# Optimization experiments

Hardware: AMD Instinct MI355X
Metric: run time of the kernel (lower is better)

Reference implementation:

```python
"""Hybrid decoder residual block (macaron FFN / parallel gated token mixers / macaron FFN).

Per layer:
  x = x + 1/2 * SwiGLU_1(RMSNorm(x))
  h = RMSNorm(x)
  p = h @ W_in   (single combined projection, columns partitioned among the
                  short-conv channels [B | C | v_c] and the attention heads [q | k | v])
  conv branch : y_c = W_c_out( B * causal_depthwise_conv3( C * v_c ) )
  attn branch : y_a = W_a_out( SWA-GQA with sinks, window 128, QK-RMSNorm, NoPE )
  gates       : [g_c, g_a] = sigmoid(h @ W_g + b_g)   (per-channel, one per branch)
  x = x + W_out( g_c * y_c + g_a * y_a )
  x = x + 1/2 * SwiGLU_2(RMSNorm(x))

Inputs : x (BATCH, SEQ, D_MODEL) float32 plus per-layer weights stacked on a leading DEPTH axis.
Output : (BATCH, SEQ, D_MODEL).
"""
import jax, jax.numpy as jnp
from jax import lax

D_MODEL = 1024
BATCH = 32
SEQ = 2048
DEPTH = 1

CONV_WIDTH = D_MODEL
CONV_K = 3
N_Q_HEADS = 16
N_KV_HEADS = 2
HEAD_DIM = 64
ATTN_WIDTH = N_Q_HEADS * HEAD_DIM
KV_WIDTH = N_KV_HEADS * HEAD_DIM
GROUP = N_Q_HEADS // N_KV_HEADS
WINDOW = 128
BLOCK = 128
PROJ_WIDTH = 3 * CONV_WIDTH + ATTN_WIDTH + 2 * KV_WIDTH
D_FF = 2816
FFN_RESIDUAL = 0.5
N_BRANCHES = 2
EPS = 1e-6
NEG_INF = -1e30


def rms_norm(x, w):
    xf = x.astype(jnp.float32)
    y = xf * lax.rsqrt(jnp.mean(xf * xf, axis=-1, keepdims=True) + EPS)
    return (y * w.astype(jnp.float32)).astype(x.dtype)


def swiglu(x, w_gate, w_up, w_down):
    return (jax.nn.silu(x @ w_gate) * (x @ w_up)) @ w_down


def causal_depthwise_conv(z, w):
    S = z.shape[1]
    zp = jnp.pad(z, ((0, 0), (CONV_K - 1, 0), (0, 0)))
    y = zp[:, 0:S] * w[0]
    for k in range(1, CONV_K):
        y = y + zp[:, k:k + S] * w[k]
    return y


def sliding_window_attention(q, k, v, sinks):
    B, S = q.shape[0], q.shape[1]
    nb = S // BLOCK
    qb = q.reshape(B, nb, BLOCK, N_KV_HEADS, GROUP, HEAD_DIM)
    pad = jnp.zeros((B, BLOCK, N_KV_HEADS, HEAD_DIM), k.dtype)
    kp = jnp.concatenate([pad, k], axis=1).reshape(B, nb + 1, BLOCK, N_KV_HEADS, HEAD_DIM)
    vp = jnp.concatenate([pad, v], axis=1).reshape(B, nb + 1, BLOCK, N_KV_HEADS, HEAD_DIM)
    kb = jnp.concatenate([kp[:, :-1], kp[:, 1:]], axis=2)
    vb = jnp.concatenate([vp[:, :-1], vp[:, 1:]], axis=2)
    scale = HEAD_DIM ** -0.5
    scores = jnp.einsum('bnqhgd,bnkhd->bnhgqk', qb, kb).astype(jnp.float32) * scale
    qpos = jnp.arange(BLOCK)[:, None] + BLOCK
    kpos = jnp.arange(2 * BLOCK)[None, :]
    band = (kpos <= qpos) & (qpos - kpos < WINDOW)
    not_pad = (jnp.arange(nb)[:, None, None] > 0) | (kpos[None] >= BLOCK)
    mask = band[None] & not_pad
    scores = jnp.where(mask[None, :, None, None], scores, NEG_INF)
    sink = sinks.astype(jnp.float32).reshape(N_KV_HEADS, GROUP)[None, None, :, :, None, None]
    sink = jnp.broadcast_to(sink, scores.shape[:-1] + (1,))
    probs = jax.nn.softmax(jnp.concatenate([scores, sink], axis=-1), axis=-1)[..., :-1]
    out = jnp.einsum('bnhgqk,bnkhd->bnqhgd', probs.astype(v.dtype), vb)
    return out.reshape(B, S, ATTN_WIDTH)


def setup_inputs(seed: int = 0) -> dict:
    key = jax.random.key(seed)
    ks = jax.random.split(key, 24)
    L, D = DEPTH, D_MODEL

    def w(k, shape, fan_in):
        return jax.random.normal(k, shape, jnp.float32) * fan_in ** -0.5

    def gain(k, shape):
        return 1.0 + 0.05 * jax.random.normal(k, shape, jnp.float32)

    return {
        "x": jax.random.normal(ks[0], (BATCH, SEQ, D), jnp.float32),
        "ffn1_norm": gain(ks[1], (L, D)),
        "ffn1_w_gate": w(ks[2], (L, D, D_FF), D),
        "ffn1_w_up": w(ks[3], (L, D, D_FF), D),
        "ffn1_w_down": w(ks[4], (L, D_FF, D), D_FF),
        "mix_norm": gain(ks[5], (L, D)),
        "w_in": w(ks[6], (L, D, PROJ_WIDTH), D),
        "conv_w": w(ks[7], (L, CONV_K, CONV_WIDTH), CONV_K),
        "q_norm": gain(ks[8], (L, HEAD_DIM)),
        "k_norm": gain(ks[9], (L, HEAD_DIM)),
        "sinks": 0.5 * jax.random.normal(ks[10], (L, N_Q_HEADS), jnp.float32),
        "w_conv_out": w(ks[11], (L, CONV_WIDTH, D), CONV_WIDTH),
        "w_attn_out": w(ks[12], (L, ATTN_WIDTH, D), ATTN_WIDTH),
        "w_branch_gate": w(ks[13], (L, D, N_BRANCHES * D), D),
        "b_branch_gate": 0.02 * jax.random.normal(ks[14], (L, N_BRANCHES * D), jnp.float32),
        "w_out": w(ks[15], (L, D, D), D),
        "ffn2_norm": gain(ks[16], (L, D)),
        "ffn2_w_gate": w(ks[17], (L, D, D_FF), D),
        "ffn2_w_up": w(ks[18], (L, D, D_FF), D),
        "ffn2_w_down": w(ks[19], (L, D_FF, D), D_FF),
    }


def reference(x, ffn1_norm, ffn1_w_gate, ffn1_w_up, ffn1_w_down, mix_norm, w_in, conv_w,
              q_norm, k_norm, sinks, w_conv_out, w_attn_out, w_branch_gate, b_branch_gate,
              w_out, ffn2_norm, ffn2_w_gate, ffn2_w_up, ffn2_w_down):
    B, S = x.shape[0], x.shape[1]
    for l in range(DEPTH):
        x = x + FFN_RESIDUAL * swiglu(rms_norm(x, ffn1_norm[l]), ffn1_w_gate[l], ffn1_w_up[l], ffn1_w_down[l])

        h = rms_norm(x, mix_norm[l])
        p = h @ w_in[l]
        c0 = 3 * CONV_WIDTH
        gb, gc, vc = jnp.split(p[..., :c0], 3, axis=-1)
        q = p[..., c0:c0 + ATTN_WIDTH].reshape(B, S, N_Q_HEADS, HEAD_DIM)
        k = p[..., c0 + ATTN_WIDTH:c0 + ATTN_WIDTH + KV_WIDTH].reshape(B, S, N_KV_HEADS, HEAD_DIM)
        v = p[..., c0 + ATTN_WIDTH + KV_WIDTH:].reshape(B, S, N_KV_HEADS, HEAD_DIM)

        y_conv = (gb * causal_depthwise_conv(gc * vc, conv_w[l])) @ w_conv_out[l]

        q = rms_norm(q, q_norm[l])
        k = rms_norm(k, k_norm[l])
        y_attn = sliding_window_attention(q, k, v, sinks[l]) @ w_attn_out[l]

        g = jax.nn.sigmoid(h @ w_branch_gate[l] + b_branch_gate[l]).reshape(B, S, N_BRANCHES, D_MODEL)
        merged = g[:, :, 0] * y_conv + g[:, :, 1] * y_attn
        x = x + merged @ w_out[l]

        x = x + FFN_RESIDUAL * swiglu(rms_norm(x, ffn2_norm[l]), ffn2_w_gate[l], ffn2_w_up[l], ffn2_w_down[l])
    return x
```

## Files before the change

kernel.hip:

```cpp
#include <hip/hip_runtime.h>
#include <hip/hip_cooperative_groups.h>
#include <cstdio>
#include <cstdint>
namespace cg = cooperative_groups;

#ifndef MK_N_LAUNCHES
#define MK_N_LAUNCHES 1
#endif

#define LAS __attribute__((address_space(3)))
typedef unsigned short bf16_t;
typedef short bf16x8 __attribute__((ext_vector_type(8)));
typedef float f32x4 __attribute__((ext_vector_type(4)));
typedef float f32x16 __attribute__((ext_vector_type(16)));
typedef unsigned u32x4 __attribute__((ext_vector_type(4)));
typedef unsigned u32x2 __attribute__((ext_vector_type(2)));
typedef float f32x2_t __attribute__((ext_vector_type(2)));
typedef __bf16 bf16x2_t __attribute__((ext_vector_type(2)));

constexpr int M = 65536, D = 1024, FF = 2816, SEQ = 2048;
constexpr int NP = 6400;
constexpr int PC_C = 0, PC_VC = 1024, PC_B = 2048, PC_Q = 3072, PC_K = 4096, PC_V = 4224, PC_GC = 4352, PC_GA = 5376;
constexpr float EPS = 1e-6f;
constexpr float LOG2E = 1.4426950408889634f;

constexpr size_t MiB = 1u << 20;
constexpr size_t WS_W1 = 0;
constexpr size_t WS_W2 = 11 * MiB;
constexpr size_t WS_W3 = 17 * MiB;
constexpr size_t WS_W4 = 30 * MiB;
constexpr size_t WS_W5 = 34 * MiB;
constexpr size_t WS_W6 = 36 * MiB;
constexpr size_t WS_W7 = 47 * MiB;
constexpr size_t WS_PART1 = 53 * MiB;
constexpr size_t WS_PART2 = 57 * MiB;
constexpr size_t WS_BAR = 61 * MiB;
constexpr size_t WS_XN = 64 * MiB;
constexpr size_t WS_P = 192 * MiB;
constexpr size_t WS_X2G = WS_P;
constexpr size_t WS_H = WS_P + 128 * MiB;
constexpr size_t WS_END = WS_P + 800 * MiB;

constexpr int RING_BYTES = 131072;
constexpr int LDS_BYTES = 163840;
constexpr int LDS_RED = RING_BYTES, LDS_BST = RING_BYTES + 4096, LDS_RSTD = RING_BYTES + 4160;

__device__ __forceinline__ unsigned cvtpk(float lo, float hi) { f32x2_t v = {lo, hi}; bf16x2_t b = __builtin_convertvector(v, bf16x2_t); return __builtin_bit_cast(unsigned, b); }
__device__ __forceinline__ float bflo(unsigned w) { return __uint_as_float(w << 16); }
__device__ __forceinline__ float bfhi(unsigned w) { return __uint_as_float(w & 0xffff0000u); }
__device__ __forceinline__ float sigmoidf_(float z) { return __builtin_amdgcn_rcpf(1.f + __expf(-z)); }
__device__ __forceinline__ float rstd_from_parts(const float* p) {
    const f32x4 a = *(const f32x4*)p;
    return rsqrtf(((a.x + a.y) + (a.z + a.w)) * (1.0f / 1024.0f) + EPS);
}

namespace pg8 {
constexpr int BM = 256, BK = 64, HALF = 128, HTB = HALF * BK * 2, STAGE_BYTES = 8 * HTB, NXCD = 8, WGM = 8;
__host__ __device__ __forceinline__ int lds_byte(int r, int c) { const int st = (r >> 4) * 2 + (c >> 5), rr = r & 15, cc = c & 31, ob = rr * 64 + cc * 2; return st * 1024 + (ob ^ (((ob >> 9) & 1) << 5)); }
__host__ __device__ __forceinline__ void stage_rc(int b, int& R, int& C) { const int st = b / 1024, sb = b % 1024, swz = sb ^ (((sb >> 9) & 1) << 5); R = (st >> 1) * 16 + swz / 64; C = (st & 1) * 32 + (swz % 64) / 2; }
__host__ __device__ __forceinline__ int perm32(int rho) { const int n = rho >> 4, i = rho & 15; return 8 * (i >> 2) + 4 * n + (i & 3); }

struct Unit { int pm, pn; };
struct Gemm { const bf16_t* A; const bf16_t* Bt; int lda, N, K; };

struct StaticOrder {
    int nM, nN, nwg, G, c;
    __device__ void init(int Mr, int N, int G_, int c_) { nM = Mr / BM; nN = N / BM; nwg = nM * nN; G = G_; c = c_; }
    __device__ bool next(int i, Unit& u) const {
        const long L = (long)i * G + c; if (L >= nwg) return false;
        int wgid = (int)L; { const int q = nwg / NXCD, r = nwg % NXCD, xcd = wgid % NXCD, off = wgid / NXCD; wgid = (xcd < r ? xcd * (q + 1) : r * (q + 1) + (xcd - r) * q) + off; }
        const int nig = WGM * nN, gid = wgid / nig, fm = gid * WGM, gsz = (nM - fm) < WGM ? (nM - fm) : WGM;
        u.pm = fm + ((wgid % nig) % gsz); u.pn = (wgid % nig) / gsz; return true;
    }
};

typedef f32x4 Acc[2][2][4][2];

struct EpiSwiglu {
    static constexpr bool HAS_MID = false; static constexpr int MID_T = -1;
    bf16_t* H; const LAS float* rtab;
    __device__ __forceinline__ void mid(Acc&, const Unit&, int, int, int, int) const {}
    __device__ __forceinline__ void operator()(const Acc& acc, const Unit& u, int wr, int wc, int fr, int fq, int ui) const {
        const int row0 = u.pm * BM + wr * 64 + fr, col0 = u.pn * HALF + wc * 32 + 8 * fq;
#pragma unroll
        for (int ai = 0; ai < 2; ++ai)
#pragma unroll
            for (int m = 0; m < 4; ++m) {
                const int row = row0 + ai * HALF + m * 16;
                const float rs = rtab ? rtab[ui * 256 + ai * HALF + wr * 64 + m * 16 + fr] : 1.0f;
                float h[8];
#pragma unroll
                for (int n = 0; n < 2; ++n)
#pragma unroll
                    for (int i = 0; i < 4; ++i) { const float g = acc[ai][0][m][n][i] * rs, up = acc[ai][1][m][n][i] * rs; h[4 * n + i] = g * sigmoidf_(g) * up; }
                u32x4 w; w.x = cvtpk(h[0], h[1]); w.y = cvtpk(h[2], h[3]); w.z = cvtpk(h[4], h[5]); w.w = cvtpk(h[6], h[7]);
                *(u32x4*)(H + (size_t)row * FF + col0) = w;
            }
    }
};

template <int MODE> struct EpiResid {
    static constexpr bool HAS_MID = false; static constexpr int MID_T = -1;
    const float* basef; const bf16_t* baseb; float* outf; bf16_t* outb; float alpha; float* part; LAS float* red;
    __device__ __forceinline__ void mid(Acc&, const Unit&, int, int, int, int) const {}
    __device__ __forceinline__ void operator()(const Acc& acc, const Unit& u, int wr, int wc, int fr, int fq, int ui) const {
        const int row0 = u.pm * BM + wr * 64 + fr, col0 = u.pn * BM + wc * 32 + 8 * fq;
#pragma unroll
        for (int ai = 0; ai < 2; ++ai)
#pragma unroll
            for (int m = 0; m < 4; ++m) {
                const int row = row0 + ai * HALF + m * 16; float ss = 0.f;
#pragma unroll
                for (int bj = 0; bj < 2; ++bj) {
                    const size_t off = (size_t)row * D + col0 + bj * HALF;
                    f32x4 b0, b1;
                    if (MODE == 0) { b0 = *(const f32x4*)(basef + off); b1 = *(const f32x4*)(basef + off + 4); }
                    else { const u32x4 w = *(const u32x4*)(baseb + off); b0 = (f32x4){bflo(w.x), bfhi(w.x), bflo(w.y), bfhi(w.y)}; b1 = (f32x4){bflo(w.z), bfhi(w.z), bflo(w.w), bfhi(w.w)}; }
                    const f32x4 v0 = b0 + acc[ai][bj][m][0] * alpha, v1 = b1 + acc[ai][bj][m][1] * alpha;
                    if (MODE == 2) { *(f32x4*)(outf + off) = v0; *(f32x4*)(outf + off + 4) = v1; }
                    else {
                        ss += (v0.x * v0.x + v0.y * v0.y) + (v0.z * v0.z + v0.w * v0.w) + (v1.x * v1.x + v1.y * v1.y) + (v1.z * v1.z + v1.w * v1.w);
                        u32x4 w; w.x = cvtpk(v0.x, v0.y); w.y = cvtpk(v0.z, v0.w); w.z = cvtpk(v1.x, v1.y); w.w = cvtpk(v1.z, v1.w); *(u32x4*)(outb + off) = w;
                    }
                }
                if (MODE != 2) { ss += __shfl_xor(ss, 16); ss += __shfl_xor(ss, 32); if (fq == 0) red[(ai * HALF + wr * 64 + m * 16 + fr) * 4 + wc] = ss; }
            }
        if (MODE != 2) {
            asm volatile("s_waitcnt lgkmcnt(0)" ::: "memory"); __builtin_amdgcn_s_barrier(); asm volatile("" ::: "memory");
            const int t = threadIdx.x;
            if (t < 256) { const f32x4 r = *(const LAS f32x4*)(red + t * 4); part[(size_t)(u.pm * BM + t) * 4 + u.pn] = (r.x + r.y) + (r.z + r.w); }
            asm volatile("s_waitcnt lgkmcnt(0)" ::: "memory"); __builtin_amdgcn_s_barrier(); asm volatile("" ::: "memory");
        }
    }
};

struct EpiProj {
    static constexpr bool HAS_MID = false; static constexpr int MID_T = -1;
    bf16_t* P; const LAS float* rtab; const float* bias;
    __device__ __forceinline__ void mid(Acc&, const Unit&, int, int, int, int) const {}
    __device__ __forceinline__ void operator()(const Acc& acc, const Unit& u, int wr, int wc, int fr, int fq, int ui) const {
        const int row0 = u.pm * BM + wr * 64 + fr, col0 = u.pn * BM + wc * 32 + 8 * fq; const bool gate = u.pn >= 17;
        f32x4 bv[2][2];
#pragma unroll
        for (int bj = 0; bj < 2; ++bj)
#pragma unroll
            for (int n = 0; n < 2; ++n) bv[bj][n] = gate ? *(const f32x4*)(bias + (col0 - PC_GC) + bj * HALF + 4 * n) : (f32x4){0.f, 0.f, 0.f, 0.f};
#pragma unroll
        for (int ai = 0; ai < 2; ++ai)
#pragma unroll
            for (int m = 0; m < 4; ++m) {
                const int row = row0 + ai * HALF + m * 16; const float rs = rtab[ui * 256 + ai * HALF + wr * 64 + m * 16 + fr];
#pragma unroll
                for (int bj = 0; bj < 2; ++bj) {
                    f32x4 v0 = acc[ai][bj][m][0] * rs + bv[bj][0], v1 = acc[ai][bj][m][1] * rs + bv[bj][1];
                    if (gate) { v0.x = sigmoidf_(v0.x); v0.y = sigmoidf_(v0.y); v0.z = sigmoidf_(v0.z); v0.w = sigmoidf_(v0.w); v1.x = sigmoidf_(v1.x); v1.y = sigmoidf_(v1.y); v1.z = sigmoidf_(v1.z); v1.w = sigmoidf_(v1.w); }
                    u32x4 w; w.x = cvtpk(v0.x, v0.y); w.y = cvtpk(v0.z, v0.w); w.z = cvtpk(v1.x, v1.y); w.w = cvtpk(v1.z, v1.w);
                    *(u32x4*)(P + (size_t)row * NP + col0 + bj * HALF) = w;
                }
            }
    }
};

struct EpiMix {
    static constexpr bool HAS_MID = true; static constexpr int MID_T = 16;
    const bf16_t* P; bf16_t* out;
    __device__ __forceinline__ void mid(Acc& acc, const Unit& u, int wr, int wc, int fr, int fq) const {
        int row0 = u.pm * BM + wr * 64 + fr; const int col0 = u.pn * BM + wc * 32 + 8 * fq;
        asm volatile("" : "+v"(row0));
#pragma unroll
        for (int ai = 0; ai < 2; ++ai)
#pragma unroll
            for (int m = 0; m < 4; ++m) {
                const int row = row0 + ai * HALF + m * 16;
#pragma unroll
                for (int bj = 0; bj < 2; ++bj) {
                    const bf16_t* pr = P + (size_t)row * NP + col0 + bj * HALF;
                    const u32x4 gc = *(const u32x4*)(pr + PC_GC), ga = *(const u32x4*)(pr + PC_GA);
                    f32x4 r0, r1;
                    r0.x = bflo(gc.x) * __builtin_amdgcn_rcpf(fmaxf(bflo(ga.x), 1e-30f)); r0.y = bfhi(gc.x) * __builtin_amdgcn_rcpf(fmaxf(bfhi(ga.x), 1e-30f));
                    r0.z = bflo(gc.y) * __builtin_amdgcn_rcpf(fmaxf(bflo(ga.y), 1e-30f)); r0.w = bfhi(gc.y) * __builtin_amdgcn_rcpf(fmaxf(bfhi(ga.y), 1e-30f));
                    r1.x = bflo(gc.z) * __builtin_amdgcn_rcpf(fmaxf(bflo(ga.z), 1e-30f)); r1.y = bfhi(gc.z) * __builtin_amdgcn_rcpf(fmaxf(bfhi(ga.z), 1e-30f));
                    r1.z = bflo(gc.w) * __builtin_amdgcn_rcpf(fmaxf(bflo(ga.w), 1e-30f)); r1.w = bfhi(gc.w) * __builtin_amdgcn_rcpf(fmaxf(bfhi(ga.w), 1e-30f));
                    acc[ai][bj][m][0] *= r0; acc[ai][bj][m][1] *= r1;
                }
                if (m & 1) asm volatile("" ::: "memory");
            }
    }
    __device__ __forceinline__ void operator()(const Acc& acc, const Unit& u, int wr, int wc, int fr, int fq, int ui) const {
        const int row0 = u.pm * BM + wr * 64 + fr, col0 = u.pn * BM + wc * 32 + 8 * fq;
#pragma unroll
        for (int ai = 0; ai < 2; ++ai)
#pragma unroll
            for (int m = 0; m < 4; ++m) {
                const int row = row0 + ai * HALF + m * 16;
#pragma unroll
                for (int bj = 0; bj < 2; ++bj) {
                    const u32x4 ga = *(const u32x4*)(P + (size_t)row * NP + col0 + bj * HALF + PC_GA);
                    f32x4 g0, g1;
                    g0.x = fmaxf(bflo(ga.x), 1e-30f); g0.y = fmaxf(bfhi(ga.x), 1e-30f); g0.z = fmaxf(bflo(ga.y), 1e-30f); g0.w = fmaxf(bfhi(ga.y), 1e-30f);
                    g1.x = fmaxf(bflo(ga.z), 1e-30f); g1.y = fmaxf(bfhi(ga.z), 1e-30f); g1.z = fmaxf(bflo(ga.w), 1e-30f); g1.w = fmaxf(bfhi(ga.w), 1e-30f);
                    const f32x4 v0 = acc[ai][bj][m][0] * g0, v1 = acc[ai][bj][m][1] * g1;
                    u32x4 w; w.x = cvtpk(v0.x, v0.y); w.y = cvtpk(v0.z, v0.w); w.z = cvtpk(v1.x, v1.y); w.w = cvtpk(v1.z, v1.w);
                    *(u32x4*)(out + (size_t)row * D + col0 + bj * HALF) = w;
                }
            }
    }
};

template <class Epi>
__device__ __forceinline__ void gemm_phase(LAS unsigned char* lds, const Gemm g, const StaticOrder& S, const Epi& E) {
    const int tid = threadIdx.x, wid = __builtin_amdgcn_readfirstlane(tid >> 6), lane = tid & 63, wr = wid >> 2, wc = wid & 3, fr = lane & 15, fq = lane >> 4;
    const int K = g.K, nt = K / BK, lda = g.lda;
    unsigned voffA[2], voffB[2];
#pragma unroll
    for (int i = 0; i < 2; ++i) { int R, C; stage_rc(tid * 16 + i * 8192, R, C); const int Rb = (R & ~31) + perm32(R & 31);
        voffA[i] = (unsigned)(R * lda + C) * 2u; voffB[i] = (unsigned)(Rb * K + C) * 2u; }
    const size_t kstep = (size_t)(BK * 2);
    const size_t hstepA = (size_t)HALF * lda * 2, hstepB = (size_t)HALF * K * 2;
    const size_t tstepA = 2 * hstepA, tstepB = 2 * hstepB;
    const unsigned ldsw = (unsigned)wid * 1024u;
    const int aoff = lds_byte(wr * 64 + fr, fq * 8), boff = lds_byte(wc * 32 + fr, fq * 8);
#define PG8_SA(b, h) (((b) * 2 + (h)) * HTB)
#define PG8_SB(b, h) ((4 + (b) * 2 + (h)) * HTB)
#define PG8_STAGE(bufoff, gbase, voff) do { _Pragma("unroll") for (int _i = 0; _i < 2; ++_i) \
        __builtin_amdgcn_global_load_lds((const unsigned*)((const char*)(gbase) + (voff)[_i]), (LAS unsigned*)(lds + (bufoff) + ldsw + _i * 8192), 16, 0, 0); } while (0)
#define PG8_LDA(dst, b, h) do { _Pragma("unroll") for (int m = 0; m < 4; ++m) _Pragma("unroll") for (int k = 0; k < 2; ++k) dst[m][k] = *(const LAS bf16x8*)(lds + PG8_SA(b, h) + aoff + m * 2048 + k * 1024); } while (0)
#define PG8_LDB(dst, b, h) do { _Pragma("unroll") for (int n = 0; n < 2; ++n) _Pragma("unroll") for (int k = 0; k < 2; ++k) dst[n][k] = *(const LAS bf16x8*)(lds + PG8_SB(b, h) + boff + n * 2048 + k * 1024); } while (0)
#define PG8_MMA(ai, bj, At, Bt) do { __builtin_amdgcn_s_setprio(1); _Pragma("unroll") for (int m = 0; m < 4; ++m) _Pragma("unroll") for (int n = 0; n < 2; ++n) _Pragma("unroll") for (int k = 0; k < 2; ++k) \
        acc[ai][bj][m][n] = __builtin_amdgcn_mfma_f32_16x16x32_bf16(Bt[n][k], At[m][k], acc[ai][bj][m][n], 0, 0, 0); __builtin_amdgcn_s_setprio(0); } while (0)
#define PG8_WAIT_V(n) asm volatile("s_waitcnt vmcnt(" #n ")" ::: "memory")
#define PG8_WAIT_L(n) asm volatile("s_waitcnt lgkmcnt(" #n ")" ::: "memory")
#define PG8_BAR __builtin_amdgcn_s_barrier()
#define PG8_SCHED __builtin_amdgcn_sched_barrier(0)
    Unit cur, nxt; int ui = 0;
    if (!S.next(0, cur)) return;
    Acc acc;
#pragma unroll
    for (int a = 0; a < 2; ++a)
#pragma unroll
        for (int b = 0; b < 2; ++b)
#pragma unroll
            for (int m = 0; m < 4; ++m)
#pragma unroll
                for (int n = 0; n < 2; ++n) acc[a][b][m][n] = (f32x4){0.f, 0.f, 0.f, 0.f};
    bf16x8 At[4][2], B0[2][2], B1[2][2];
    const char* cA = (const char*)g.A + (size_t)cur.pm * tstepA; const char* cB = (const char*)g.Bt + (size_t)cur.pn * tstepB;
    PG8_STAGE(PG8_SB(0, 0), cB, voffB); PG8_STAGE(PG8_SB(0, 1), cB + hstepB, voffB); PG8_STAGE(PG8_SA(0, 0), cA, voffA); PG8_STAGE(PG8_SA(0, 1), cA + hstepA, voffA);
    if (wr == 1) PG8_BAR;
    PG8_WAIT_V(2); PG8_BAR;
    PG8_STAGE(PG8_SB(1, 0), cB + kstep, voffB); PG8_STAGE(PG8_SA(1, 0), cA + kstep, voffA); PG8_STAGE(PG8_SB(1, 1), cB + hstepB + kstep, voffB);
    PG8_WAIT_V(6); PG8_BAR;
    for (;;) {
        const bool has_next = S.next(ui + 1, nxt);
        const char* nA = has_next ? (const char*)g.A + (size_t)nxt.pm * tstepA : cA; const char* nB = has_next ? (const char*)g.Bt + (size_t)nxt.pn * tstepB : cB;
        for (int t = 0; t < nt; t += 2) {
            if constexpr (Epi::HAS_MID) { if (t == Epi::MID_T) { E.mid(acc, cur, wr, wc, fr, fq); PG8_SCHED; } }
            const bool last = (t == nt - 2);
            const char* a1 = cA + (size_t)(t + 1) * kstep;
            const char* a2 = last ? nA : cA + (size_t)(t + 2) * kstep; const char* b2 = last ? nB : cB + (size_t)(t + 2) * kstep;
            const char* a3 = a2 + kstep; const char* b3 = b2 + kstep;
            PG8_LDB(B0, 0, 0); PG8_LDB(B1, 0, 1); PG8_SCHED; PG8_LDA(At, 0, 0); PG8_STAGE(PG8_SA(1, 1), a1 + hstepA, voffA);
            PG8_WAIT_V(8); PG8_WAIT_L(0); PG8_BAR; PG8_MMA(0, 0, At, B0); PG8_MMA(0, 1, At, B1); PG8_BAR; PG8_SCHED;
            PG8_LDA(At, 0, 1); PG8_STAGE(PG8_SB(0, 0), b2, voffB); PG8_STAGE(PG8_SB(0, 1), b2 + hstepB, voffB); PG8_STAGE(PG8_SA(0, 0), a2, voffA);
            PG8_WAIT_V(8); PG8_WAIT_L(0); PG8_BAR; PG8_MMA(1, 0, At, B0); PG8_MMA(1, 1, At, B1); PG8_BAR; PG8_SCHED;
            PG8_LDB(B0, 1, 0); PG8_LDB(B1, 1, 1); PG8_SCHED; PG8_LDA(At, 1, 0); PG8_STAGE(PG8_SA(0, 1), a2 + hstepA, voffA);
            PG8_WAIT_V(8); PG8_WAIT_L(0); PG8_BAR; PG8_MMA(0, 0, At, B0); PG8_MMA(0, 1, At, B1); PG8_BAR; PG8_SCHED;
            PG8_LDA(At, 1, 1); PG8_STAGE(PG8_SB(1, 0), b3, voffB); PG8_STAGE(PG8_SB(1, 1), b3 + hstepB, voffB); PG8_STAGE(PG8_SA(1, 0), a3, voffA);
            PG8_WAIT_V(8); PG8_WAIT_L(0); PG8_BAR; PG8_MMA(1, 0, At, B0); PG8_MMA(1, 1, At, B1); PG8_BAR; PG8_SCHED;
// ... 117 lines not shown
            u32x4 o;
            o.x = cvtpk(bflo(qraw[d0].x) * rs * w0.x, bfhi(qraw[d0].x) * rs * w0.y); o.y = cvtpk(bflo(qraw[d0].y) * rs * w0.z, bfhi(qraw[d0].y) * rs * w0.w);
            o.z = cvtpk(bflo(qraw[d0].z) * rs * w1.x, bfhi(qraw[d0].z) * rs * w1.y); o.w = cvtpk(bflo(qraw[d0].w) * rs * w1.z, bfhi(qraw[d0].w) * rs * w1.w);
            qr[d0] = __builtin_bit_cast(bf16x8, o);
        }
        f32x16 S[5];
#pragma unroll
        for (int c = 0; c < 5; ++c) {
            f32x16 p;
#pragma unroll
            for (int r = 0; r < 16; ++r) p[r] = 0.f;
#pragma unroll
            for (int d0 = 0; d0 < 4; ++d0) {
                const bf16x8 kf = *(const LAS bf16x8*)(lds + LDS_K + (32 * (j + c) + r32) * KPB + (16 * d0 + 8 * hi) * 2);
                p = __builtin_amdgcn_mfma_f32_32x32x16_bf16(kf, qr[d0], p, 0, 0, 0);
            }
            S[c] = p;
        }
#pragma unroll
        for (int r = 0; r < 16; ++r) { const int kl = crow(r, hi); if (!(kl > r32)) S[0][r] = NEG; if (!(kl <= r32)) S[4][r] = NEG; }
        if (n == 0) {
#pragma unroll
            for (int c = 0; c < 5; ++c) if (j + c < 4) {
#pragma unroll
                for (int r = 0; r < 16; ++r) S[c][r] = NEG; }
        }
        float mx = sink2;
#pragma unroll
        for (int c = 0; c < 5; ++c)
#pragma unroll
            for (int r = 0; r < 16; ++r) mx = fmaxf(mx, S[c][r]);
        mx = fmaxf(mx, __shfl_xor(mx, 32));
        float l = 0.f;
#pragma unroll
        for (int c = 0; c < 5; ++c)
#pragma unroll
            for (int r = 0; r < 16; ++r) { const float p = __builtin_amdgcn_exp2f(S[c][r] - mx); S[c][r] = p; l += p; }
        l += __shfl_xor(l, 32);
        l += __builtin_amdgcn_exp2f(sink2 - mx);
        f32x16 o0, o1;
#pragma unroll
        for (int r = 0; r < 16; ++r) { o0[r] = 0.f; o1[r] = 0.f; }
#pragma unroll
        for (int c = 0; c < 5; ++c)
#pragma unroll
            for (int s = 0; s < 2; ++s) {
                u32x4 pw; pw.x = cvtpk(S[c][8 * s + 0], S[c][8 * s + 1]); pw.y = cvtpk(S[c][8 * s + 2], S[c][8 * s + 3]); pw.z = cvtpk(S[c][8 * s + 4], S[c][8 * s + 5]); pw.w = cvtpk(S[c][8 * s + 6], S[c][8 * s + 7]);
                const bf16x8 pa = __builtin_bit_cast(bf16x8, pw);
                const int kv0 = 32 * (j + c) + 16 * s + 4 * hi;
                { const LAS unsigned char* va = lds + LDS_V + (r32 * VP + kv0) * 2;
                  const u32x2 lo = *(const LAS u32x2*)va, hh = *(const LAS u32x2*)(va + 16);
                  const u32x4 vb = {lo.x, lo.y, hh.x, hh.y};
                  o0 = __builtin_amdgcn_mfma_f32_32x32x16_bf16(pa, __builtin_bit_cast(bf16x8, vb), o0, 0, 0, 0); }
                { const LAS unsigned char* va = lds + LDS_V + ((32 + r32) * VP + kv0) * 2;
                  const u32x2 lo = *(const LAS u32x2*)va, hh = *(const LAS u32x2*)(va + 16);
                  const u32x4 vb = {lo.x, lo.y, hh.x, hh.y};
                  o1 = __builtin_amdgcn_mfma_f32_32x32x16_bf16(pa, __builtin_bit_cast(bf16x8, vb), o1, 0, 0, 0); }
            }
        if (hi == 0) wsf[r32] = __builtin_amdgcn_rcpf(l);
        asm volatile("s_waitcnt lgkmcnt(0)" ::: "memory");
#pragma unroll
        for (int r = 0; r < 16; ++r) { const int orow = crow(r, hi); const float rl = wsf[orow];
            stg[orow * 64 + r32] = (bf16_t)(cvtpk(o0[r] * rl, 0.f) & 0xffffu); stg[orow * 64 + 32 + r32] = (bf16_t)(cvtpk(o1[r] * rl, 0.f) & 0xffffu); }
        asm volatile("s_waitcnt lgkmcnt(0)" ::: "memory");
#pragma unroll
        for (int i = 0; i < 4; ++i) { const int row = i * 8 + (lane >> 3), ch = lane & 7; const u32x4 v = *(const LAS u32x4*)(stg + row * 64 + ch * 8);
            *(u32x4*)(P + (rowbase + T0 + 32 * j + row) * NP + PC_Q + h * 64 + ch * 8) = v; }
        asm volatile("s_waitcnt lgkmcnt(0)" ::: "memory");
    }
}
}

__device__ __forceinline__ void conv_pass(bf16_t* P, const float* cw, int gtid, int nthreads) {
    for (int it = gtid; it < (M / 16) * 128; it += nthreads) {
        const int c8 = (it & 127) * 8; const size_t r0 = (size_t)(it >> 7) * 16; const int t0 = (int)(r0 & (SEQ - 1));
        float w0[8], w1[8], w2[8], z1[8], z2[8];
        { const f32x4 a = *(const f32x4*)(cw + c8), b = *(const f32x4*)(cw + c8 + 4); w0[0] = a.x; w0[1] = a.y; w0[2] = a.z; w0[3] = a.w; w0[4] = b.x; w0[5] = b.y; w0[6] = b.z; w0[7] = b.w; }
        { const f32x4 a = *(const f32x4*)(cw + D + c8), b = *(const f32x4*)(cw + D + c8 + 4); w1[0] = a.x; w1[1] = a.y; w1[2] = a.z; w1[3] = a.w; w1[4] = b.x; w1[5] = b.y; w1[6] = b.z; w1[7] = b.w; }
        { const f32x4 a = *(const f32x4*)(cw + 2 * D + c8), b = *(const f32x4*)(cw + 2 * D + c8 + 4); w2[0] = a.x; w2[1] = a.y; w2[2] = a.z; w2[3] = a.w; w2[4] = b.x; w2[5] = b.y; w2[6] = b.z; w2[7] = b.w; }
        if (t0 == 0) {
#pragma unroll
            for (int e = 0; e < 8; ++e) { z1[e] = 0.f; z2[e] = 0.f; }
        } else {
            const bf16_t* pa = P + (r0 - 2) * NP + c8; const bf16_t* pb = P + (r0 - 1) * NP + c8;
            const u32x4 ca = *(const u32x4*)(pa + PC_C), va = *(const u32x4*)(pa + PC_VC), cb = *(const u32x4*)(pb + PC_C), vb = *(const u32x4*)(pb + PC_VC);
#pragma unroll
            for (int e = 0; e < 4; ++e) { z2[2 * e] = bflo(ca[e]) * bflo(va[e]); z2[2 * e + 1] = bfhi(ca[e]) * bfhi(va[e]); z1[2 * e] = bflo(cb[e]) * bflo(vb[e]); z1[2 * e + 1] = bfhi(cb[e]) * bfhi(vb[e]); }
        }
#pragma unroll 4
        for (int rr = 0; rr < 16; ++rr) {
            bf16_t* pr = P + (r0 + rr) * NP + c8;
            const u32x4 cc = *(const u32x4*)(pr + PC_C), vv = *(const u32x4*)(pr + PC_VC), bb = *(const u32x4*)(pr + PC_B);
            float z0[8], y[8];
#pragma unroll
            for (int e = 0; e < 4; ++e) { z0[2 * e] = bflo(cc[e]) * bflo(vv[e]); z0[2 * e + 1] = bfhi(cc[e]) * bfhi(vv[e]); }
#pragma unroll
            for (int e = 0; e < 8; ++e) y[e] = w0[e] * z2[e] + w1[e] * z1[e] + w2[e] * z0[e];
            u32x4 o;
#pragma unroll
            for (int e = 0; e < 4; ++e) o[e] = cvtpk(bflo(bb[e]) * y[2 * e], bfhi(bb[e]) * y[2 * e + 1]);
            *(u32x4*)(pr + PC_B) = o;
#pragma unroll
            for (int e = 0; e < 8; ++e) { z2[e] = z1[e]; z1[e] = z0[e]; }
        }
    }
}


#define XB_TMO      128
#define XB_XCNT(j)  (256  + 64 * (j))
#define XB_XSUB(j)  (1280 + 64 * (j))
#define XB_XGEN(j)  (2304 + 64 * (j))
#define XB_TOP      3328
#define XB_TOPGEN   3392
#define XCD_BAR_WORDS 3456
#define XB_SPIN_CAP (1u << 22)
__device__ __forceinline__ unsigned xb_ld(unsigned* p)              { return __hip_atomic_load(p, __ATOMIC_RELAXED, __HIP_MEMORY_SCOPE_AGENT); }
__device__ __forceinline__ unsigned xb_add(unsigned* p, unsigned v) { return __hip_atomic_fetch_add(p, v, __ATOMIC_RELAXED, __HIP_MEMORY_SCOPE_AGENT); }
__device__ __forceinline__ unsigned xb_xcc_id() { return (unsigned)__builtin_amdgcn_s_getreg((3 << 11) | 20) & 0xFu; }
#define XB_SPIN(cond, bar) do { unsigned _sp = 0; while (cond) { __builtin_amdgcn_s_sleep(1); \
    if ((++_sp & 255u) == 0u) { if (xb_ld(&(bar)[XB_TMO])) break; if (_sp > XB_SPIN_CAP) { atomicAdd(&(bar)[XB_TMO], 1u); break; } } } } while (0)
struct XcdBarrier { unsigned* bar; unsigned x; volatile LAS unsigned* st; };
__device__ __forceinline__ XcdBarrier xcd_barrier_post(unsigned* bar, volatile LAS unsigned* st) {
    XcdBarrier b; b.bar = bar; b.x = xb_xcc_id(); b.st = st;
    if (threadIdx.x == 0) (void)xb_add(&bar[XB_XCNT(b.x)], 1u);
    return b;
}
__device__ __forceinline__ void xcd_barrier_complete(unsigned* bar, unsigned x, unsigned& nloc, unsigned& nx) {
    const unsigned G = gridDim.x * gridDim.y * gridDim.z;
    unsigned sum, cnt, mine, sp = 0u;
    for (;;) {
        sum = 0u; cnt = 0u; mine = 0u;
#pragma unroll
        for (unsigned j = 0; j < 16; ++j) { const unsigned c = xb_ld(&bar[XB_XCNT(j)]); sum += c; cnt += (c > 0u) ? 1u : 0u; mine = (j == x) ? c : mine; }
        if (sum == G) break;
        __builtin_amdgcn_s_sleep(1);
        if ((++sp & 255u) == 0u) { if (xb_ld(&bar[XB_TMO])) break; if (sp > XB_SPIN_CAP) { atomicAdd(&bar[XB_TMO], 1u); break; } }
    }
    nloc = mine > 0u ? mine : 1u; nx = cnt > 0u ? cnt : 1u;
}
__device__ __forceinline__ void xcd_barrier(const XcdBarrier& b) {
    asm volatile("s_waitcnt vmcnt(0)" ::: "memory");
    __syncthreads();
    if (threadIdx.x == 0) {
        unsigned* bar = b.bar;
        __builtin_amdgcn_s_waitcnt(0);
        unsigned nloc = b.st[0], nx = b.st[1];
        if (nloc == 0u) { xcd_barrier_complete(bar, b.x, nloc, nx); b.st[0] = nloc; b.st[1] = nx; }
        const unsigned old = xb_add(&bar[XB_XSUB(b.x)], 1u);
        const unsigned gen = old / nloc;
        if (old + 1u == (gen + 1u) * nloc) {
            __builtin_amdgcn_fence(__ATOMIC_RELEASE, "agent");
            asm volatile("s_waitcnt vmcnt(0)" ::: "memory");
            const unsigned og = xb_add(&bar[XB_TOP], 1u);
            const unsigned tg = og / nx;
            if (og + 1u == (tg + 1u) * nx) xb_add(&bar[XB_TOPGEN], 1u);
            else XB_SPIN(xb_ld(&bar[XB_TOPGEN]) == tg, bar);
            __builtin_amdgcn_fence(__ATOMIC_ACQUIRE, "agent");
            xb_add(&bar[XB_XGEN(b.x)], 1u);
            asm volatile("s_waitcnt vmcnt(0)" ::: "memory");
        } else {
            XB_SPIN(xb_ld(&bar[XB_XGEN(b.x)]) == gen, bar);
            __builtin_amdgcn_fence(__ATOMIC_ACQUIRE, "agent");
            asm volatile("s_waitcnt vmcnt(0)" ::: "memory");
        }
    }
    __syncthreads();
}

__device__ __forceinline__ void rstd_prepass(const pg8::StaticOrder& S, const float* part, LAS float* tab, int tid) {
    if (tid < 256) {
        for (int i0 = 0; i0 < 32; i0 += 8) {
            f32x4 v[8]; bool ok[8];
#pragma unroll
            for (int j = 0; j < 8; ++j) { pg8::Unit u; ok[j] = S.next(i0 + j, u); v[j] = ok[j] ? *(const f32x4*)(part + (size_t)(u.pm * 256 + tid) * 4) : (f32x4){0.f, 0.f, 0.f, 0.f}; }
#pragma unroll
            for (int j = 0; j < 8; ++j) if (ok[j] && (i0 + j) < 25) tab[(i0 + j) * 256 + tid] = rsqrtf(((v[j].x + v[j].y) + (v[j].z + v[j].w)) * (1.0f / 1024.0f) + EPS);
        }
    }
    asm volatile("s_waitcnt vmcnt(0) lgkmcnt(0)" ::: "memory"); __syncthreads();
}

struct Args { const float* in[20]; float* out; unsigned char* ws; int ph_lo, ph_hi; };
enum { I_X = 0, I_N1, I_WG1, I_WU1, I_WD1, I_NM, I_WIN, I_CONVW, I_QN, I_KN, I_SINK, I_WCO, I_WAO, I_WBG, I_BBG, I_WOUT, I_N2, I_WG2, I_WU2, I_WD2 };

__global__ void __launch_bounds__(512, 2) fwd(Args a) {
    extern __shared__ __attribute__((aligned(16))) unsigned char lds_raw[];
    LAS unsigned char* lds = (LAS unsigned char*)lds_raw;
    const int tid = threadIdx.x, lane = tid & 63, wave = __builtin_amdgcn_readfirstlane(tid >> 6);
    const int G = gridDim.x, bx = blockIdx.x;
    const int vcu = (G % 8 == 0) ? (bx % 8) * (G / 8) + bx / 8 : bx;
    unsigned char* ws = a.ws;
    bf16_t* W1 = (bf16_t*)(ws + WS_W1); bf16_t* W2 = (bf16_t*)(ws + WS_W2); bf16_t* W3 = (bf16_t*)(ws + WS_W3); bf16_t* W4 = (bf16_t*)(ws + WS_W4);
    bf16_t* W5 = (bf16_t*)(ws + WS_W5); bf16_t* W6 = (bf16_t*)(ws + WS_W6); bf16_t* W7 = (bf16_t*)(ws + WS_W7);
    float* PART1 = (float*)(ws + WS_PART1); float* PART2 = (float*)(ws + WS_PART2);
    bf16_t* XN = (bf16_t*)(ws + WS_XN); bf16_t* P = (bf16_t*)(ws + WS_P); bf16_t* X2G = (bf16_t*)(ws + WS_X2G); bf16_t* HB = (bf16_t*)(ws + WS_H);
    const int lo = a.ph_lo, hi = a.ph_hi;
#ifndef PH_MASK
#define PH_MASK 0x1ff
#endif
#define IN(k) (((PH_MASK >> (k)) & 1) && lo <= (k) && (k) < hi)
    volatile LAS unsigned* bst = (volatile LAS unsigned*)(lds + LDS_BST);
    if (tid < 2) bst[tid] = 0u;
    __syncthreads();
#if MK_N_LAUNCHES == 1
    XcdBarrier xbar = xcd_barrier_post((unsigned*)(ws + WS_BAR), bst);
    if (a.ph_lo < 0) cg::this_grid().sync();
#define SEAM(k) do { if (IN(k) && IN((k) + 1)) xcd_barrier(xbar); } while (0)
#else
#define SEAM(k) do { } while (0)
#endif

    if (IN(0)) {
        LAS float* scr = (LAS float*)(lds + wave * 16384);
        const int gw = vcu * 8 + wave, NGW = G * 8;
        constexpr int NB_FF = FF / 32, IT_GU = 16 * NB_FF, IT_DN = (FF / 64) * 32, IT_IN = 16 * 136, IT_BG = 16 * 64, IT_SQ = 16 * 32;
        constexpr int NITEMS = 4 * IT_GU + 2 * IT_DN + IT_IN + IT_BG + 3 * IT_SQ;
        for (int it = gw; it < NITEMS; it += NGW) {
            int r = it;
            if (r < 4 * IT_GU) {
                const int which = r / IT_GU; r -= which * IT_GU; const int kb = r / NB_FF, nb = r % NB_FF, n0 = nb * 32;
                const float* W = a.in[which == 0 ? I_WG1 : which == 1 ? I_WU1 : which == 2 ? I_WG2 : I_WU2];
                p0_transpose_item(W, FF, (which < 2) ? W1 : W6, D, 0, 256 * (n0 >> 7) + 128 * (which & 1) + (n0 & 127), kb * 64, n0, scr, lane, (which < 2) ? nullptr : a.in[I_N2]); continue; }
            r -= 4 * IT_GU;
            if (r < 2 * IT_DN) { const int which = r / IT_DN; r -= which * IT_DN; const int kb = r / 32, nb = r % 32;
                p0_transpose_item(a.in[which ? I_WD2 : I_WD1], D, which ? W7 : W2, FF, 0, nb * 32, kb * 64, nb * 32, scr, lane); continue; }
            r -= 2 * IT_DN;
            if (r < IT_IN) { const int kb = r / 136, nb = r % 136, n0 = nb * 32;
                const int dr = n0 < 1024 ? n0 + 2048 : (n0 < 3072 ? n0 - 1024 : n0);
                p0_transpose_item(a.in[I_WIN], 4352, W3, D, 0, dr, kb * 64, n0, scr, lane, a.in[I_NM]); continue; }
            r -= IT_IN;
            if (r < IT_BG) { const int kb = r / 64, nb = r % 64; p0_transpose_item(a.in[I_WBG], 2048, W3, D, 0, PC_GC + nb * 32, kb * 64, nb * 32, scr, lane, a.in[I_NM]); continue; }
            r -= IT_BG;
            { const int which = r / IT_SQ; r -= which * IT_SQ; const int kb = r / 32, nb = r % 32;
              if (which == 0) p0_transpose_item(a.in[I_WCO], D, W4, 2048, 0, nb * 32, kb * 64, nb * 32, scr, lane);
              else if (which == 1) p0_transpose_item(a.in[I_WAO], D, W4, 2048, 1024, nb * 32, kb * 64, nb * 32, scr, lane);
              else p0_transpose_item(a.in[I_WOUT], D, W5, D, 0, nb * 32, kb * 64, nb * 32, scr, lane); }
        }
        const float* x = a.in[I_X]; const float* g1 = a.in[I_N1];
        f32x4 gv[4];
#pragma unroll
        for (int j = 0; j < 4; ++j) gv[j] = ((const f32x4*)g1)[64 * j + lane];
        for (int m0 = gw * 4; m0 < M; m0 += NGW * 4) {
            f32x4 v[4][4]; float sq[4];
#pragma unroll
            for (int r = 0; r < 4; ++r) { const f32x4* xr = (const f32x4*)(x + (size_t)(m0 + r) * D) + lane;
#pragma unroll
                for (int j = 0; j < 4; ++j) v[r][j] = xr[64 * j]; }
#pragma unroll
            for (int r = 0; r < 4; ++r) { float s = 0.f;
#pragma unroll
                for (int j = 0; j < 4; ++j) s += (v[r][j].x * v[r][j].x + v[r][j].y * v[r][j].y) + (v[r][j].z * v[r][j].z + v[r][j].w * v[r][j].w);
                sq[r] = s; }
#pragma unroll
            for (int o = 1; o < 64; o <<= 1) {
#pragma unroll
                for (int r = 0; r < 4; ++r) sq[r] += __shfl_xor(sq[r], o); }
#pragma unroll
            for (int r = 0; r < 4; ++r) { const float rstd = rsqrtf(sq[r] * (1.f / D) + EPS);
                u32x2* o8 = (u32x2*)(XN + (size_t)(m0 + r) * D) + lane;
#pragma unroll
                for (int j = 0; j < 4; ++j) { u32x2 o; o.x = cvtpk(v[r][j].x * rstd * gv[j].x, v[r][j].y * rstd * gv[j].y); o.y = cvtpk(v[r][j].z * rstd * gv[j].z, v[r][j].w * rstd * gv[j].w); o8[64 * j] = o; } }
        }
        asm volatile("s_waitcnt vmcnt(0) lgkmcnt(0)" ::: "memory"); __syncthreads();
    }
    SEAM(0);
    if (IN(1)) { pg8::Gemm g{XN, W1, D, 2 * FF, D}; pg8::StaticOrder S; S.init(M, 2 * FF, G, bx); pg8::EpiSwiglu E{HB, nullptr}; pg8::gemm_phase(lds, g, S, E); }
    SEAM(1);
    LAS float* red = (LAS float*)(lds + LDS_RED); LAS float* rstdl = (LAS float*)(lds + LDS_RSTD);
    if (IN(2)) { pg8::Gemm g{HB, W2, FF, D, FF}; pg8::StaticOrder S; S.init(M, D, G, bx); pg8::EpiResid<0> E{a.in[I_X], nullptr, nullptr, XN, 0.5f, PART1, red}; pg8::gemm_phase(lds, g, S, E); }
    SEAM(2);
    if (IN(3)) { pg8::Gemm g{XN, W3, D, NP, D}; pg8::StaticOrder S; S.init(M, NP, G, bx); rstd_prepass(S, PART1, rstdl, tid); pg8::EpiProj E{P, rstdl, a.in[I_BBG]}; pg8::gemm_phase(lds, g, S, E); }
    SEAM(3);
    if (IN(4)) {
        conv_pass(P, a.in[I_CONVW], vcu * 512 + tid, G * 512);
        {
            att::KVRegs R; int unit = vcu;
            if (unit < 1024) att::kv_load(R, P, unit, tid);
            for (; unit < 1024; unit += G) {
                att::kv_write(R, lds, a.in[I_KN], tid);
                __syncthreads();
                if (unit + G < 1024) att::kv_load(R, P, unit + G, tid);
                att::attn_compute(lds, P, a.in[I_QN], a.in[I_SINK], unit, wave, lane);
                __syncthreads();
            }
        }
        asm volatile("s_waitcnt vmcnt(0) lgkmcnt(0)" ::: "memory"); __syncthreads();
    }
    SEAM(4);
    bf16_t* MG = (bf16_t*)a.out;
    if (IN(5)) { pg8::Gemm g{P + PC_B, W4, NP, D, 2048}; pg8::StaticOrder S; S.init(M, D, G, bx); pg8::EpiMix E{P, MG}; pg8::gemm_phase(lds, g, S, E); }
    SEAM(5);
    if (IN(6)) { pg8::Gemm g{MG, W5, D, D, D}; pg8::StaticOrder S; S.init(M, D, G, bx); pg8::EpiResid<1> E{nullptr, XN, nullptr, X2G, 1.0f, PART2, red}; pg8::gemm_phase(lds, g, S, E); }
    SEAM(6);
    if (IN(7)) { pg8::Gemm g{X2G, W6, D, 2 * FF, D}; pg8::StaticOrder S; S.init(M, 2 * FF, G, bx); rstd_prepass(S, PART2, rstdl, tid); pg8::EpiSwiglu E{HB, rstdl}; pg8::gemm_phase(lds, g, S, E); }
    SEAM(7);
    if (IN(8)) { pg8::Gemm g{HB, W7, FF, D, FF}; pg8::StaticOrder S; S.init(M, D, G, bx); pg8::EpiResid<2> E{nullptr, X2G, a.out, nullptr, 0.5f, nullptr, red}; pg8::gemm_phase(lds, g, S, E); }
#undef IN
#undef SEAM
}

extern "C" void kernel_launch(void* const* d_in, const int* in_sizes, int n_in, void* d_out, int out_size, void* d_ws, size_t ws_size, hipStream_t stream) {
    static int grid = 0;
    if (grid == 0) {
        if (n_in != 20 || in_sizes[0] != M * D || out_size != M * D || ws_size < WS_END) { fprintf(stderr, "kernel_launch: unexpected shapes (n_in %d, in0 %d, out %d, ws %zu < %zu)\n", n_in, n_in > 0 ? in_sizes[0] : -1, out_size, ws_size, (size_t)WS_END); grid = -1; return; }
        int dev = 0, cus = 0, per_cu = 0;
        hipGetDevice(&dev); hipDeviceGetAttribute(&cus, hipDeviceAttributeMultiprocessorCount, dev);
        if (hipFuncSetAttribute((const void*)fwd, hipFuncAttributeMaxDynamicSharedMemorySize, LDS_BYTES) != hipSuccess) { fprintf(stderr, "kernel_launch: hipFuncSetAttribute failed\n"); grid = -1; return; }
        hipOccupancyMaxActiveBlocksPerMultiprocessor(&per_cu, (const void*)fwd, 512, LDS_BYTES);
        (void)hipGetLastError();
        if (per_cu < 1) per_cu = 1;
        grid = cus * 1;
        fprintf(stderr, "kernel_launch: cus %d per_cu %d grid %d\n", cus, per_cu, grid);
    }
    if (grid < 0) return;
    Args a{};
    for (int i = 0; i < 20; ++i) a.in[i] = (const float*)d_in[i];
    a.out = (float*)d_out; a.ws = (unsigned char*)d_ws;
#if MK_N_LAUNCHES == 1
    (void)hipMemsetAsync((char*)d_ws + WS_BAR, 0, XCD_BAR_WORDS * 4, stream);
    a.ph_lo = 0; a.ph_hi = 9;
    void* args[] = {&a};
    hipError_t e = hipLaunchCooperativeKernel((const void*)fwd, dim3(grid), dim3(512), args, LDS_BYTES, stream);
    if (e != hipSuccess) fprintf(stderr, "cooperative launch failed: %s (grid %d)\n", hipGetErrorString(e), grid);
#else
    for (int p = 0; p < 9; ++p) { a.ph_lo = p; a.ph_hi = p + 1; hipLaunchKernelGGL(fwd, dim3(grid), dim3(512), LDS_BYTES, stream, a); }
#endif
}
```

Before: 3.554 ms.

## Fuse C*v_c product into projection GEMM epilogue and shrink P buffer

The input-projection weight columns for C and v_c are interleaved per 128-column half-tile, so each GEMM tile's epilogue holds both operands and writes their product z directly. This cuts the stored projection width and removes one operand load per row in the conv pass. The SwiGLU epilogue also shares one reciprocal between two sigmoids, and a compiler memory fence in another epilogue is moved. The change carries risk in the column remapping and offsets across the transpose, epilogue, conv and attention consumers.

```diff
diff --git a/kernel.hip b/kernel.hip
--- a/kernel.hip
+++ b/kernel.hip
@@ -19,8 +19,9 @@
 typedef __bf16 bf16x2_t __attribute__((ext_vector_type(2)));
 
 constexpr int M = 65536, D = 1024, FF = 2816, SEQ = 2048;
-constexpr int NP = 6400;
-constexpr int PC_C = 0, PC_VC = 1024, PC_B = 2048, PC_Q = 3072, PC_K = 4096, PC_V = 4224, PC_GC = 4352, PC_GA = 5376;
+constexpr int NP = 5376;
+constexpr int N3 = 6400;
+constexpr int PC_Z = 0, PC_B = 1024, PC_Q = 2048, PC_K = 3072, PC_V = 3200, PC_GC = 3328, PC_GA = 4352;
 constexpr float EPS = 1e-6f;
 constexpr float LOG2E = 1.4426950408889634f;
 
@@ -39,7 +40,7 @@
 constexpr size_t WS_P = 192 * MiB;
 constexpr size_t WS_X2G = WS_P;
 constexpr size_t WS_H = WS_P + 128 * MiB;
-constexpr size_t WS_END = WS_P + 800 * MiB;
+constexpr size_t WS_END = WS_P + 672 * MiB;
 
 constexpr int RING_BYTES = 131072;
 constexpr int LDS_BYTES = 163840;
@@ -92,7 +93,11 @@
 #pragma unroll
                 for (int n = 0; n < 2; ++n)
 #pragma unroll
-                    for (int i = 0; i < 4; ++i) { const float g = acc[ai][0][m][n][i] * rs, up = acc[ai][1][m][n][i] * rs; h[4 * n + i] = g * sigmoidf_(g) * up; }
+                    for (int i = 0; i < 4; i += 2) {
+                        const float g0 = acc[ai][0][m][n][i] * rs, g1 = acc[ai][0][m][n][i + 1] * rs, u0 = acc[ai][1][m][n][i] * rs, u1 = acc[ai][1][m][n][i + 1] * rs;
+                        const float d0 = 1.f + __expf(fminf(-g0, 40.f)), d1 = 1.f + __expf(fminf(-g1, 40.f));
+                        const float r = __builtin_amdgcn_rcpf(d0 * d1);
+                        h[4 * n + i] = g0 * u0 * (d1 * r); h[4 * n + i + 1] = g1 * u1 * (d0 * r); }
                 u32x4 w; w.x = cvtpk(h[0], h[1]); w.y = cvtpk(h[2], h[3]); w.z = cvtpk(h[4], h[5]); w.w = cvtpk(h[6], h[7]);
                 *(u32x4*)(H + (size_t)row * FF + col0) = w;
             }
@@ -139,7 +144,21 @@
     bf16_t* P; const LAS float* rtab; const float* bias;
     __device__ __forceinline__ void mid(Acc&, const Unit&, int, int, int, int) const {}
     __device__ __forceinline__ void operator()(const Acc& acc, const Unit& u, int wr, int wc, int fr, int fq, int ui) const {
-        const int row0 = u.pm * BM + wr * 64 + fr, col0 = u.pn * BM + wc * 32 + 8 * fq; const bool gate = u.pn >= 17;
+        const int row0 = u.pm * BM + wr * 64 + fr;
+        if (u.pn < 8) {
+            const int col0 = PC_Z + u.pn * HALF + wc * 32 + 8 * fq;
+#pragma unroll
+            for (int ai = 0; ai < 2; ++ai)
+#pragma unroll
+                for (int m = 0; m < 4; ++m) {
+                    const int row = row0 + ai * HALF + m * 16; const float rs = rtab[ui * 256 + ai * HALF + wr * 64 + m * 16 + fr]; const float rs2 = rs * rs;
+                    const f32x4 v0 = acc[ai][0][m][0] * acc[ai][1][m][0] * rs2, v1 = acc[ai][0][m][1] * acc[ai][1][m][1] * rs2;
+                    u32x4 w; w.x = cvtpk(v0.x, v0.y); w.y = cvtpk(v0.z, v0.w); w.z = cvtpk(v1.x, v1.y); w.w = cvtpk(v1.z, v1.w);
+                    *(u32x4*)(P + (size_t)row * NP + col0) = w;
+                }
+            return;
+        }
+        const int col0 = u.pn * BM - 1024 + wc * 32 + 8 * fq; const bool gate = u.pn >= 17;
         f32x4 bv[2][2];
 #pragma unroll
         for (int bj = 0; bj < 2; ++bj)
@@ -183,7 +202,7 @@
                     r1.z = bflo(gc.w) * __builtin_amdgcn_rcpf(fmaxf(bflo(ga.w), 1e-30f)); r1.w = bfhi(gc.w) * __builtin_amdgcn_rcpf(fmaxf(bfhi(ga.w), 1e-30f));
                     acc[ai][bj][m][0] *= r0; acc[ai][bj][m][1] *= r1;
                 }
-                if (m & 1) asm volatile("" ::: "memory");
+                if (m == 3) asm volatile("" ::: "memory");
             }
     }
     __device__ __forceinline__ void operator()(const Acc& acc, const Unit& u, int wr, int wc, int fr, int fq, int ui) const {
@@ -467,18 +486,17 @@
 #pragma unroll
             for (int e = 0; e < 8; ++e) { z1[e] = 0.f; z2[e] = 0.f; }
         } else {
-            const bf16_t* pa = P + (r0 - 2) * NP + c8; const bf16_t* pb = P + (r0 - 1) * NP + c8;
-            const u32x4 ca = *(const u32x4*)(pa + PC_C), va = *(const u32x4*)(pa + PC_VC), cb = *(const u32x4*)(pb + PC_C), vb = *(const u32x4*)(pb + PC_VC);
-#pragma unroll
-            for (int e = 0; e < 4; ++e) { z2[2 * e] = bflo(ca[e]) * bflo(va[e]); z2[2 * e + 1] = bfhi(ca[e]) * bfhi(va[e]); z1[2 * e] = bflo(cb[e]) * bflo(vb[e]); z1[2 * e + 1] = bfhi(cb[e]) * bfhi(vb[e]); }
-        }
-#pragma unroll 4
+            const u32x4 za = *(const u32x4*)(P + (r0 - 2) * NP + PC_Z + c8), zb = *(const u32x4*)(P + (r0 - 1) * NP + PC_Z + c8);
+#pragma unroll
+            for (int e = 0; e < 4; ++e) { z2[2 * e] = bflo(za[e]); z2[2 * e + 1] = bfhi(za[e]); z1[2 * e] = bflo(zb[e]); z1[2 * e + 1] = bfhi(zb[e]); }
+        }
+#pragma unroll 8
         for (int rr = 0; rr < 16; ++rr) {
             bf16_t* pr = P + (r0 + rr) * NP + c8;
-            const u32x4 cc = *(const u32x4*)(pr + PC_C), vv = *(const u32x4*)(pr + PC_VC), bb = *(const u32x4*)(pr + PC_B);
+            const u32x4 zz = *(const u32x4*)(pr + PC_Z), bb = *(const u32x4*)(pr + PC_B);
             float z0[8], y[8];
 #pragma unroll
-            for (int e = 0; e < 4; ++e) { z0[2 * e] = bflo(cc[e]) * bflo(vv[e]); z0[2 * e + 1] = bfhi(cc[e]) * bfhi(vv[e]); }
+            for (int e = 0; e < 4; ++e) { z0[2 * e] = bflo(zz[e]); z0[2 * e + 1] = bfhi(zz[e]); }
 #pragma unroll
             for (int e = 0; e < 8; ++e) y[e] = w0[e] * z2[e] + w1[e] * z1[e] + w2[e] * z0[e];
             u32x4 o;
@@ -490,7 +508,6 @@
         }
     }
 }
-
 
 #define XB_TMO      128
 #define XB_XCNT(j)  (256  + 64 * (j))
@@ -612,10 +629,11 @@
                 p0_transpose_item(a.in[which ? I_WD2 : I_WD1], D, which ? W7 : W2, FF, 0, nb * 32, kb * 64, nb * 32, scr, lane); continue; }
             r -= 2 * IT_DN;
             if (r < IT_IN) { const int kb = r / 136, nb = r % 136, n0 = nb * 32;
-                const int dr = n0 < 1024 ? n0 + 2048 : (n0 < 3072 ? n0 - 1024 : n0);
+                const int cz = (n0 - 1024) & 1023;
+                const int dr = n0 < 1024 ? n0 + 2048 : (n0 < 2048 ? 256 * (cz >> 7) + (cz & 127) : (n0 < 3072 ? 256 * (cz >> 7) + 128 + (cz & 127) : n0));
                 p0_transpose_item(a.in[I_WIN], 4352, W3, D, 0, dr, kb * 64, n0, scr, lane, a.in[I_NM]); continue; }
             r -= IT_IN;
-            if (r < IT_BG) { const int kb = r / 64, nb = r % 64; p0_transpose_item(a.in[I_WBG], 2048, W3, D, 0, PC_GC + nb * 32, kb * 64, nb * 32, scr, lane, a.in[I_NM]); continue; }
+            if (r < IT_BG) { const int kb = r / 64, nb = r % 64; p0_transpose_item(a.in[I_WBG], 2048, W3, D, 0, 4352 + nb * 32, kb * 64, nb * 32, scr, lane, a.in[I_NM]); continue; }
             r -= IT_BG;
             { const int which = r / IT_SQ; r -= which * IT_SQ; const int kb = r / 32, nb = r % 32;
               if (which == 0) p0_transpose_item(a.in[I_WCO], D, W4, 2048, 0, nb * 32, kb * 64, nb * 32, scr, lane);
@@ -655,7 +673,7 @@
     LAS float* red = (LAS float*)(lds + LDS_RED); LAS float* rstdl = (LAS float*)(lds + LDS_RSTD);
     if (IN(2)) { pg8::Gemm g{HB, W2, FF, D, FF}; pg8::StaticOrder S; S.init(M, D, G, bx); pg8::EpiResid<0> E{a.in[I_X], nullptr, nullptr, XN, 0.5f, PART1, red}; pg8::gemm_phase(lds, g, S, E); }
     SEAM(2);
-    if (IN(3)) { pg8::Gemm g{XN, W3, D, NP, D}; pg8::StaticOrder S; S.init(M, NP, G, bx); rstd_prepass(S, PART1, rstdl, tid); pg8::EpiProj E{P, rstdl, a.in[I_BBG]}; pg8::gemm_phase(lds, g, S, E); }
+    if (IN(3)) { pg8::Gemm g{XN, W3, D, N3, D}; pg8::StaticOrder S; S.init(M, N3, G, bx); rstd_prepass(S, PART1, rstdl, tid); pg8::EpiProj E{P, rstdl, a.in[I_BBG]}; pg8::gemm_phase(lds, g, S, E); }
     SEAM(3);
     if (IN(4)) {
         conv_pass(P, a.in[I_CONVW], vcu * 512 + tid, G * 512);
```

Result: no change. 3.540 ms (-0.4%).
